# Kernel optimization log

Hardware: AMD Instinct MI355X
Metric: run time of the kernel (lower is better)

## Reference

```python
"""Hybrid parallel-head-group backbone for a diffusion / flow-matching generator (DEPTH layers).

Each layer is one adaLN-modulated mixer sub-layer. A pre-RMSNorm input feeds ONE combined input
projection whose columns are split among three parallel head groups:
  A: multi-scale centred pooling (PoolFormer style, 4 channel groups, windows 2/4/8/16)
  B: Fourier token mixing (FNet style, real part of 2-D DFT over (positions, channels), 4 groups)
  C: multi-head latent attention (DeepSeek style: low-rank q / kv, decoupled rotary key with
     2-D axial rotary positions on latent tokens, per-head QK RMS norm)
Each group is multiplied by its own SiLU gate path, outputs are concatenated and sent through
ONE output projection, then added to the residual with the adaLN gate.
Context tokens form an un-noised prefix through the same weights (modulated by c_ctx); they only
read context; latent queries attend in one softmax to all latent keys plus all context keys.

Inputs:  x (BATCH, SEQ, D_MODEL), c (BATCH, D_MODEL), ctx (BATCH, CTX_LEN, D_MODEL), c_ctx (D_MODEL,),
         per-layer weights stacked on a leading DEPTH axis.
Output:  latent stream (BATCH, SEQ, D_MODEL).
"""
import jax, jax.numpy as jnp
from jax import lax

D_MODEL = 2048
BATCH = 4
SEQ = 4096
DEPTH = 2

CTX_LEN = 256
GRID_W = 64

D_MIX = D_MODEL
POOL_WIDTH = D_MIX // 4
POOL_WINDOWS = (2, 4, 8, 16)
POOL_GROUPS = 4
FNET_WIDTH = D_MIX // 4
FNET_HEADS = 4
MLA_HEADS = 8
QK_NOPE_DIM = 128
QK_ROPE_DIM = 64
QK_HEAD_DIM = QK_NOPE_DIM + QK_ROPE_DIM
V_HEAD_DIM = 128
MLA_WIDTH = MLA_HEADS * V_HEAD_DIM
Q_LORA_RANK = D_MODEL // 4
KV_LORA_RANK = D_MODEL // 4
N_FREQ_PER_AXIS = QK_ROPE_DIM // 4
ROPE_THETA = 10000.0
EPS = 1e-6
Q_BLOCK = 128
SM_SCALE = QK_HEAD_DIM ** -0.5

OFF_POOL = 0
OFF_POOL_GATE = OFF_POOL + POOL_WIDTH
OFF_FNET = OFF_POOL_GATE + POOL_WIDTH
OFF_FNET_GATE = OFF_FNET + FNET_WIDTH
OFF_CQ = OFF_FNET_GATE + FNET_WIDTH
OFF_CKV = OFF_CQ + Q_LORA_RANK
OFF_KROPE = OFF_CKV + KV_LORA_RANK
OFF_MLA_GATE = OFF_KROPE + QK_ROPE_DIM
D_IN = OFF_MLA_GATE + MLA_WIDTH


def _rmsnorm(x, w):
    xf = x.astype(jnp.float32)
    y = xf * lax.rsqrt(jnp.mean(xf * xf, axis=-1, keepdims=True) + EPS)
    return (y * w.astype(jnp.float32)).astype(x.dtype)


def _rotate_half(x):
    x1, x2 = jnp.split(x, 2, axis=-1)
    return jnp.concatenate([-x2, x1], axis=-1)


def _axial_rope_tables(n_tokens):
    rows = n_tokens // GRID_W
    r, col = jnp.meshgrid(jnp.arange(rows, dtype=jnp.float32),
                          jnp.arange(GRID_W, dtype=jnp.float32), indexing='ij')
    inv_freq = ROPE_THETA ** (-jnp.arange(N_FREQ_PER_AXIS, dtype=jnp.float32) / N_FREQ_PER_AXIS)
    ang_r = r.reshape(-1)[:, None] * inv_freq
    ang_c = col.reshape(-1)[:, None] * inv_freq
    ang = jnp.concatenate([ang_r, ang_r, ang_c, ang_c], axis=-1)
    return jnp.cos(ang), jnp.sin(ang)


def _apply_axial_rope(x, cos, sin):
    half = QK_ROPE_DIM // 2
    xf = x.astype(jnp.float32)
    rot = jnp.concatenate([_rotate_half(xf[..., :half]), _rotate_half(xf[..., half:])], axis=-1)
    return (xf * cos[:, None, :] + rot * sin[:, None, :]).astype(x.dtype)


def _rope_tail(x, cos, sin):
    return jnp.concatenate([x[..., :QK_NOPE_DIM], _apply_axial_rope(x[..., QK_NOPE_DIM:], cos, sin)], axis=-1)


def _window_mean_minus_self(x, w):
    n = x.shape[1]
    lo = w // 2
    hi = w - lo - 1
    xf = x.astype(jnp.float32)
    csum = jnp.concatenate([jnp.zeros_like(xf[:, :1]), jnp.cumsum(xf, axis=1)], axis=1)
    t = jnp.arange(n)
    start = jnp.clip(t - lo, 0, n)
    end = jnp.clip(t + hi + 1, 0, n)
    count = (end - start).astype(jnp.float32)[None, :, None]
    return ((csum[:, end] - csum[:, start]) / count - xf).astype(x.dtype)


def _pool_mixer(u, pool_w, pool_scale):
    b, n, _ = u.shape
    g = u.reshape(b, n, POOL_GROUPS, POOL_WIDTH // POOL_GROUPS)
    pooled = jnp.stack([_window_mean_minus_self(g[:, :, i], w) for i, w in enumerate(POOL_WINDOWS)], axis=2)
    y = jnp.einsum('blgc,gcd->blgd', pooled, pool_w).reshape(b, n, POOL_WIDTH)
    return y * pool_scale


def _fourier_mixer(u, fnet_w):
    b, n, _ = u.shape
    g = u.reshape(b, n, FNET_HEADS, FNET_WIDTH // FNET_HEADS).astype(jnp.float32)
    f = jnp.fft.fft2(g, axes=(1, 3), norm='ortho').real.astype(u.dtype)
    return jnp.einsum('blgc,gcd->blgd', f, fnet_w).reshape(b, n, FNET_WIDTH)


def _mla_q(p, q_norm_w, w_uq, q_head_norm_w):
    cq = _rmsnorm(p[..., OFF_CQ:OFF_CKV], q_norm_w)
    q = cq @ w_uq
    q = q.reshape(q.shape[0], q.shape[1], MLA_HEADS, QK_HEAD_DIM)
    return _rmsnorm(q, q_head_norm_w)


def _mla_kv(kv_in, kv_norm_w, w_ukv, k_head_norm_w):
    b, n, _ = kv_in.shape
    ckv = _rmsnorm(kv_in[..., :KV_LORA_RANK], kv_norm_w)
    k_rope = kv_in[..., KV_LORA_RANK:]
    kv = (ckv @ w_ukv).reshape(b, n, MLA_HEADS, QK_NOPE_DIM + V_HEAD_DIM)
    k_nope, v = kv[..., :QK_NOPE_DIM], kv[..., QK_NOPE_DIM:]
    k = jnp.concatenate([k_nope, jnp.broadcast_to(k_rope[:, :, None, :], (b, n, MLA_HEADS, QK_ROPE_DIM))], axis=-1)
    return _rmsnorm(k, k_head_norm_w), v


def _softmax_attend(q, k, v):
    s = jnp.einsum('bqhd,bkhd->bhqk', q, k).astype(jnp.float32) * SM_SCALE
    p = jax.nn.softmax(s, axis=-1).astype(v.dtype)
    return jnp.einsum('bhqk,bkhd->bqhd', p, v)


def _attend_blocked(q, k, v):
    b, n, h, dq = q.shape
    nb = n // Q_BLOCK
    qb = q.reshape(b, nb, Q_BLOCK, h, dq).transpose(1, 0, 2, 3, 4)
    o = lax.map(lambda blk: _softmax_attend(blk, k, v), qb)
    return o.transpose(1, 0, 2, 3, 4).reshape(b, n, h * V_HEAD_DIM)


def _mixer_concat(p, mla_out, pool_w, pool_scale, fnet_w):
    a = jax.nn.silu(p[..., OFF_POOL_GATE:OFF_FNET]) * _pool_mixer(p[..., OFF_POOL:OFF_POOL_GATE], pool_w, pool_scale)
    f = jax.nn.silu(p[..., OFF_FNET_GATE:OFF_CQ]) * _fourier_mixer(p[..., OFF_FNET:OFF_FNET_GATE], fnet_w)
    m = jax.nn.silu(p[..., OFF_MLA_GATE:D_IN]) * mla_out
    return jnp.concatenate([a, f, m], axis=-1)


def _layer(x, ctx, c, c_ctx, norm_w, w_ada, b_ada, w_in, pool_w, pool_scale, fnet_w,
           q_norm_w, w_uq, kv_norm_w, w_ukv, q_head_norm_w, k_head_norm_w, w_out, ctx_out):
    shift, scale, gate = jnp.split(jax.nn.silu(c) @ w_ada + b_ada, 3, axis=-1)
    shift_c, scale_c, gate_c = jnp.split(jax.nn.silu(c_ctx) @ w_ada + b_ada, 3, axis=-1)
    h = _rmsnorm(x, norm_w) * (1.0 + scale[:, None, :]) + shift[:, None, :]
    hc = _rmsnorm(ctx, norm_w) * (1.0 + scale_c) + shift_c

    if ctx_out:
        pc = hc @ w_in
        kvc_in = pc[..., OFF_CKV:OFF_MLA_GATE]
    else:
        kvc_in = hc @ w_in[:, OFF_CKV:OFF_MLA_GATE]
    k_c, v_c = _mla_kv(kvc_in, kv_norm_w, w_ukv, k_head_norm_w)

    p = h @ w_in
    cos, sin = _axial_rope_tables(x.shape[1])
    q = _rope_tail(_mla_q(p, q_norm_w, w_uq, q_head_norm_w), cos, sin)
    k_l, v_l = _mla_kv(p[..., OFF_CKV:OFF_MLA_GATE], kv_norm_w, w_ukv, k_head_norm_w)
    k_l = _rope_tail(k_l, cos, sin)
    attn = _attend_blocked(q, jnp.concatenate([k_c, k_l], axis=1), jnp.concatenate([v_c, v_l], axis=1))
    y = _mixer_concat(p, attn, pool_w, pool_scale, fnet_w) @ w_out
    x = x + gate[:, None, :] * y

    if ctx_out:
        q_c = _mla_q(pc, q_norm_w, w_uq, q_head_norm_w)
        attn_c = _softmax_attend(q_c, k_c, v_c).reshape(ctx.shape[0], ctx.shape[1], MLA_WIDTH)
        yc = _mixer_concat(pc, attn_c, pool_w, pool_scale, fnet_w) @ w_out
        ctx = ctx + gate_c * yc
    return x, ctx


def setup_inputs(seed: int = 0) -> dict:
    key = jax.random.key(seed)
    ks = jax.random.split(key, 20)
    f32 = jnp.float32
    nrm = lambda k, shape, s: jax.random.normal(k, shape, f32) * s
    gpc = POOL_WIDTH // POOL_GROUPS
    gfc = FNET_WIDTH // FNET_HEADS
    return {
        'x': nrm(ks[0], (BATCH, SEQ, D_MODEL), 1.0),
        'c': nrm(ks[1], (BATCH, D_MODEL), 1.0),
        'ctx': nrm(ks[2], (BATCH, CTX_LEN, D_MODEL), 1.0),
        'c_ctx': nrm(ks[3], (D_MODEL,), 1.0),
        'norm_w': 1.0 + nrm(ks[4], (DEPTH, D_MODEL), 0.02),
        'w_ada': nrm(ks[5], (DEPTH, D_MODEL, 3 * D_MODEL), 0.5 * D_MODEL ** -0.5),
        'b_ada': nrm(ks[6], (DEPTH, 3 * D_MODEL), 0.02),
        'w_in': nrm(ks[7], (DEPTH, D_MODEL, D_IN), D_MODEL ** -0.5),
        'pool_w': nrm(ks[8], (DEPTH, POOL_GROUPS, gpc, gpc), gpc ** -0.5),
        'pool_scale': 1.0 + nrm(ks[9], (DEPTH, POOL_WIDTH), 0.1),
        'fnet_w': nrm(ks[10], (DEPTH, FNET_HEADS, gfc, gfc), gfc ** -0.5),
        'q_norm_w': 1.0 + nrm(ks[11], (DEPTH, Q_LORA_RANK), 0.02),
        'w_uq': nrm(ks[12], (DEPTH, Q_LORA_RANK, MLA_HEADS * QK_HEAD_DIM), Q_LORA_RANK ** -0.5),
        'kv_norm_w': 1.0 + nrm(ks[13], (DEPTH, KV_LORA_RANK), 0.02),
        'w_ukv': nrm(ks[14], (DEPTH, KV_LORA_RANK, MLA_HEADS * (QK_NOPE_DIM + V_HEAD_DIM)), KV_LORA_RANK ** -0.5),
        'q_head_norm_w': 1.0 + nrm(ks[15], (DEPTH, QK_HEAD_DIM), 0.02),
        'k_head_norm_w': 1.0 + nrm(ks[16], (DEPTH, QK_HEAD_DIM), 0.02),
        'w_out': nrm(ks[17], (DEPTH, D_MIX, D_MODEL), D_MIX ** -0.5),
    }


def reference(x, c, ctx, c_ctx, norm_w, w_ada, b_ada, w_in, pool_w, pool_scale, fnet_w,
              q_norm_w, w_uq, kv_norm_w, w_ukv, q_head_norm_w, k_head_norm_w, w_out):
    for i in range(DEPTH):
        x, ctx = _layer(x, ctx, c, c_ctx, norm_w[i], w_ada[i], b_ada[i], w_in[i], pool_w[i], pool_scale[i],
                        fnet_w[i], q_norm_w[i], w_uq[i], kv_norm_w[i], w_ukv[i], q_head_norm_w[i],
                        k_head_norm_w[i], w_out[i], i < DEPTH - 1)
    return x
```

## Files before the change

kernel.hip:

```cpp
#include <hip/hip_runtime.h>
#include <hip/hip_bf16.h>
#include <cstdio>
#include <cstdint>
#include <cmath>

#ifndef MK_ONE_LAUNCH
#define MK_ONE_LAUNCH 1
#endif
#ifndef REP_EJ
#define REP_EJ 0
#endif
#ifndef REP_F
#define REP_F 0
#endif
#ifndef REP_P
#define REP_P 0
#endif

constexpr int DM = 2048, NB = 4, SEQ = 4096, NL = 2, CTX = 256;
constexpr int MLAT = NB * SEQ, MCTX = NB * CTX, MT = MLAT + MCTX;
constexpr int DIN = 4160, NIN = 4352;
constexpr int OFF_POOL = 0, OFF_PGATE = 512, OFF_FNET = 1024, OFF_FGATE = 1536, OFF_CQ = 2048, OFF_CKV = 2560, OFF_KROPE = 3072, OFF_MGATE = 3136;
constexpr int NH = 8, DQK = 192, NQ = NH * DQK, NKV = NH * 256;
constexpr int PCSW = 2304;
// ... 33 lines not shown
static_assert(WS_END <= (size_t)512 * 1024 * 1024, "workspace map exceeds 512 MiB");

#define LAS __attribute__((address_space(3)))
typedef unsigned short bf16_t;
typedef short bf16x8 __attribute__((ext_vector_type(8)));
typedef short s16x4 __attribute__((ext_vector_type(4)));
typedef float f32x4 __attribute__((ext_vector_type(4)));
typedef float f32x2 __attribute__((ext_vector_type(2)));
typedef float f32x16 __attribute__((ext_vector_type(16)));
typedef unsigned u32x4 __attribute__((ext_vector_type(4)));
typedef unsigned u32x2 __attribute__((ext_vector_type(2)));
#define RLX_AGENT __ATOMIC_RELAXED, __HIP_MEMORY_SCOPE_AGENT

__device__ __forceinline__ int lane_id() { int r; asm volatile("v_mbcnt_lo_u32_b32 %0, -1, 0\n\tv_mbcnt_hi_u32_b32 %0, -1, %0" : "=v"(r)); return r; }
__device__ __forceinline__ unsigned f2bf(float f) { unsigned u = __builtin_bit_cast(unsigned, f); return (u + 0x7fffu + ((u >> 16) & 1u)) >> 16; }
__device__ __forceinline__ unsigned pk2(float lo, float hi) { return f2bf(lo) | (f2bf(hi) << 16); }
__device__ __forceinline__ float bf2f(unsigned short h) { return __builtin_bit_cast(float, (unsigned)h << 16); }
__device__ __forceinline__ float bflo(unsigned w) { return __builtin_bit_cast(float, w << 16); }
__device__ __forceinline__ float bfhi(unsigned w) { return __builtin_bit_cast(float, w & 0xffff0000u); }
__device__ __forceinline__ float siluf(float v) { return v * __builtin_amdgcn_rcpf(1.f + __builtin_amdgcn_exp2f(-1.4426950408889634f * v)); }
template <int O> __device__ __forceinline__ float lane_xor(float v) {
    return __builtin_bit_cast(float, __builtin_amdgcn_ds_swizzle(__builtin_bit_cast(int, v), (O << 10) | 0x1f));
}
__device__ __forceinline__ float wave_sum(float v) {
    v += lane_xor<1>(v); v += lane_xor<2>(v); v += lane_xor<4>(v); v += lane_xor<8>(v); v += lane_xor<16>(v);
    auto rr = __builtin_amdgcn_permlane32_swap(__float_as_uint(v), __float_as_uint(v), false, false);
    return __uint_as_float(rr[0]) + __uint_as_float(rr[1]);
}
__device__ __forceinline__ float wave_max(float v) {
    v = fmaxf(v, lane_xor<1>(v)); v = fmaxf(v, lane_xor<2>(v)); v = fmaxf(v, lane_xor<4>(v)); v = fmaxf(v, lane_xor<8>(v)); v = fmaxf(v, lane_xor<16>(v));
    auto rr = __builtin_amdgcn_permlane32_swap(__float_as_uint(v), __float_as_uint(v), false, false);
    return fmaxf(__uint_as_float(rr[0]), __uint_as_float(rr[1]));
}
__device__ __forceinline__ void unpack8(const u32x4 w, float* f) {
    f[0] = bflo(w.x); f[1] = bfhi(w.x); f[2] = bflo(w.y); f[3] = bfhi(w.y); f[4] = bflo(w.z); f[5] = bfhi(w.z); f[6] = bflo(w.w); f[7] = bfhi(w.w);
}
__device__ __forceinline__ u32x4 pack8(const float* f) { u32x4 w; w.x = pk2(f[0], f[1]); w.y = pk2(f[2], f[3]); w.z = pk2(f[4], f[5]); w.w = pk2(f[6], f[7]); return w; }

namespace pg8 {
#define PG8_LAS __attribute__((address_space(3)))
constexpr int BM = 256, BK = 64, HALF = 128, HTB = HALF * BK * 2, STAGE_BYTES = 8 * HTB, NXCD = 8, WGM = 8;
__host__ __device__ __forceinline__ int lds_byte(int r, int c) { const int st = (r >> 4) * 2 + (c >> 5), rr = r & 15, cc = c & 31, ob = rr * 64 + cc * 2; return st * 1024 + (ob ^ (((ob >> 9) & 1) << 5)); }
__host__ __device__ __forceinline__ void stage_rc(int b, int& R, int& C) { const int st = b / 1024, sb = b % 1024, swz = sb ^ (((sb >> 9) & 1) << 5); R = (st >> 1) * 16 + swz / 64; C = (st & 1) * 32 + (swz % 64) / 2; }
__host__ __device__ __forceinline__ int perm32(int rho) { const int n = rho >> 4, i = rho & 15; return 8 * (i >> 2) + 4 * n + (i & 3); }

struct Unit { int pm, pn; };
struct Gemm { const bf16_t* A; const bf16_t* Bt; int lda, ldb, K, mper; long abatch; };

template <int WG_M> struct StaticOrderT {
    int nM, nN, nwg, G, c;
    __device__ void init(int nM_, int nN_, int G_, int c_) { nM = nM_; nN = nN_; nwg = nM * nN; G = G_; c = c_; }
    __device__ bool next(int i, Unit& u) const {
        const long L = (long)i * G + c; if (c < 0 || L >= nwg) return false;
        int wgid = (int)L; { const int q = nwg / NXCD, r = nwg % NXCD, xcd = wgid % NXCD, off = wgid / NXCD; wgid = (xcd < r ? xcd * (q + 1) : r * (q + 1) + (xcd - r) * q) + off; }
        const int nig = WG_M * nN, gid = wgid / nig, fm = gid * WG_M, rem = wgid - gid * nig;
        u.pm = fm + (rem % WG_M); u.pn = rem / WG_M; return true;
    }
};
typedef StaticOrderT<4> StaticOrder;
struct RangeOrder {
    int nM, nN, first, last, G, c;
    __device__ void init(int nM_, int nN_, int G_, int c_) { nM = nM_; nN = nN_; first = 0; last = nM_ * nN_; G = G_; c = (c_ >= 0 && c_ < G_) ? c_ : -1; }
    __device__ void init_range(int nM_, int nN_, int first_, int last_, int G_, int c_) { nM = nM_; nN = nN_; first = first_; last = last_; G = G_; c = (c_ >= 0 && c_ < G_) ? c_ : -1; }
    __device__ bool next(int i, Unit& u) const {
        if (c < 0) return false; const long L = (long)first + (long)i * G + c; if (L >= last) return false;
        u.pm = (int)(L % nM); u.pn = (int)(L / nM); return true;
// ... 358 lines not shown
    if constexpr (!ALIGN_EPI) { if (wr == 0) PG8_BAR; }
    PG8_BAR;
#undef PG8_TA
#undef PG8_TB
#undef PG8_SA
#undef PG8_SB
#undef PG8_STAGE
#undef PG8_LDA
#undef PG8_LDB
#undef PG8_MMA
#undef PG8_WAIT_V
#undef PG8_WAIT_L
#undef PG8_BAR
#undef PG8_SCHED
}
}

namespace att {
constexpr int NW = 8, QBLK = 32, KVBLK = 64;
constexpr float SCALE = 0.07216878364870322f;
#ifndef ATT_SDEPTH
#define ATT_SDEPTH 1
#endif
constexpr int SDEPTH = ATT_SDEPTH;
#ifndef ATT_QKT_GRP
#define ATT_QKT_GRP 4
#endif
constexpr int QKT_GRP = ATT_QKT_GRP;
constexpr int LDQ = NQ, LDKK = NQ, LDV = NKV;
constexpr int KPITCH = 400;
constexpr int SHM_V = KVBLK * 128 * 2, SHM_K = KVBLK * KPITCH;
constexpr int SHM_QR = 2 * SHM_V + 2 * SHM_K + NW * 64 * 4;
#ifndef ATT_NQR
#define ATT_NQR 6
#endif
constexpr int NQR = ATT_NQR, QLB = (12 - NQR) * 1024;
constexpr int SHM_ATTN = SHM_QR + NW * QLB;
#define KSWZ(row, colB) ((row) * KPITCH + (colB))
#define SBAR() __builtin_amdgcn_sched_barrier(0)
__device__ __forceinline__ int crow(int r, int hi) { return (r & 3) + 8 * (r >> 2) + 4 * hi; }
__device__ __forceinline__ unsigned cvtpk(float lo, float hi) { unsigned r; asm volatile("v_cvt_pk_bf16_f32 %0, %1, %2" : "=v"(r) : "v"(lo), "v"(hi)); return r; }

__device__ __forceinline__ void partialSM(f32x16& p0, f32x16& p1, float) {
#pragma unroll
    for (int r = 0; r < 16; ++r) p0[r] = __builtin_amdgcn_exp2f(p0[r]);
}
__device__ __forceinline__ void finishSM(f32x16& p0, f32x16& p1, float& l_reg, bf16x8& pa0, bf16x8& pa1, bf16x8& pa2, bf16x8& pa3) {
#pragma unroll
    for (int r = 0; r < 16; ++r) p1[r] = __builtin_amdgcn_exp2f(p1[r]);
    float s0 = p0[0] + p1[0], s1 = p0[1] + p1[1], s2 = p0[2] + p1[2], s3 = p0[3] + p1[3];
#pragma unroll
    for (int r = 4; r < 16; r += 4) { s0 += p0[r] + p1[r]; s1 += p0[r + 1] + p1[r + 1]; s2 += p0[r + 2] + p1[r + 2]; s3 += p0[r + 3] + p1[r + 3]; }
    l_reg += (s0 + s1) + (s2 + s3);
#define PK4(P, BASE, OUT) do { unsigned a0 = cvtpk(P[BASE + 0], P[BASE + 1]), a1 = cvtpk(P[BASE + 2], P[BASE + 3]);   \
    unsigned b0 = cvtpk(P[BASE + 4], P[BASE + 5]), b1 = cvtpk(P[BASE + 6], P[BASE + 7]);                              \
    auto r0 = __builtin_amdgcn_permlane32_swap(a0, b0, false, false); auto r1 = __builtin_amdgcn_permlane32_swap(a1, b1, false, false); \
    u32x4 w = {r0[0], r1[0], r0[1], r1[1]}; OUT = *reinterpret_cast<bf16x8*>(&w); } while (0)
    PK4(p0, 0, pa0); PK4(p0, 8, pa1); PK4(p1, 0, pa2); PK4(p1, 8, pa3);
#undef PK4
}
template <int OFF> __device__ __forceinline__ void lds_rd128(bf16x8& d, unsigned a) { asm volatile("ds_read_b128 %0, %1 offset:%2" : "=v"(d) : "v"(a), "i"(OFF) : "memory"); }
template <int N> __device__ __forceinline__ void lds_wait2(bf16x8& a, bf16x8& b) { asm volatile("s_waitcnt lgkmcnt(%2)" : "+v"(a), "+v"(b) : "i"(N) : "memory"); }
template <int N> __device__ __forceinline__ void lds_wait3(bf16x8& a, bf16x8& b, bf16x8& c) { asm volatile("s_waitcnt lgkmcnt(%3)" : "+v"(a), "+v"(b), "+v"(c) : "i"(N) : "memory"); }
constexpr int qkt_cnt(int d0) { return (d0 > 11) ? 0 : ((d0 >= NQR) ? 3 : 2); }
template <int KOFF, int D0> struct QktStep {
    static __device__ __forceinline__ void load(bf16x8& k0, bf16x8& k1, bf16x8& q, unsigned kad, unsigned qa) {
        lds_rd128<KOFF + D0 * 32>(k0, kad); lds_rd128<KOFF + 32 * KPITCH + D0 * 32>(k1, kad);
// ... 233 lines not shown
__device__ __forceinline__ unsigned xb_xcc_id() { return (unsigned)__builtin_amdgcn_s_getreg((3 << 11) | 20) & 0xFu; }
#define XB_SPIN(cond, bar) do { unsigned _sp = 0; while (cond) { __builtin_amdgcn_s_sleep(1); \
    if ((++_sp & 255u) == 0u) { if (xb_ld(&(bar)[XB_TMO])) break; if (_sp > XB_SPIN_CAP) { atomicAdd(&(bar)[XB_TMO], 1u); break; } } } } while (0)
struct XcdBarrier { unsigned* bar; unsigned x; volatile LAS unsigned* st; };
__device__ __forceinline__ XcdBarrier xcd_barrier_post(unsigned* bar, volatile LAS unsigned* st, int tid) {
    XcdBarrier b; b.bar = bar; b.x = xb_xcc_id(); b.st = st;
    if (tid == 0) (void)xb_add(&bar[XB_XCNT(b.x)], 1u);
    return b;
}
__device__ __forceinline__ void xcd_barrier_complete(unsigned* bar, unsigned x, unsigned& nloc, unsigned& nx) {
    const unsigned G = gridDim.x * gridDim.y * gridDim.z;
    unsigned sum, cnt, mine, sp = 0u;
    for (;;) {
        sum = 0u; cnt = 0u; mine = 0u;
#pragma unroll
        for (unsigned j = 0; j < 16; ++j) { const unsigned c = xb_ld(&bar[XB_XCNT(j)]); sum += c; cnt += (c > 0u) ? 1u : 0u; mine = (j == x) ? c : mine; }
        if (sum == G) break;
        __builtin_amdgcn_s_sleep(1);
        if ((++sp & 255u) == 0u) { if (xb_ld(&bar[XB_TMO])) break; if (sp > XB_SPIN_CAP) { atomicAdd(&bar[XB_TMO], 1u); break; } }
    }
    nloc = mine > 0u ? mine : 1u; nx = cnt > 0u ? cnt : 1u;
}
__device__ __forceinline__ void xcd_barrier(const XcdBarrier& b, int tid) {
    asm volatile("s_waitcnt vmcnt(0)" ::: "memory");
    __syncthreads();
    if (tid == 0) {
        unsigned* bar = b.bar;
        __builtin_amdgcn_s_waitcnt(0);
        unsigned nloc = b.st[0], nx = b.st[1];
        if (nloc == 0u) { xcd_barrier_complete(bar, b.x, nloc, nx); b.st[0] = nloc; b.st[1] = nx; }
        const unsigned old = xb_add(&bar[XB_XSUB(b.x)], 1u);
        const unsigned gen = old / nloc;
        if (old + 1u == (gen + 1u) * nloc) {
            __builtin_amdgcn_fence(__ATOMIC_RELEASE, "agent");
            asm volatile("s_waitcnt vmcnt(0)" ::: "memory");
            const unsigned og = xb_add(&bar[XB_TOP], 1u);
            const unsigned tg = og / nx;
            if (og + 1u == (tg + 1u) * nx) xb_add(&bar[XB_TOPGEN], 1u);
            else XB_SPIN(xb_ld(&bar[XB_TOPGEN]) == tg, bar);
            __builtin_amdgcn_fence(__ATOMIC_ACQUIRE, "agent");
            xb_add(&bar[XB_XGEN(b.x)], 1u);
            asm volatile("s_waitcnt vmcnt(0)" ::: "memory");
        } else {
            XB_SPIN(xb_ld(&bar[XB_XGEN(b.x)]) == gen, bar);
            __builtin_amdgcn_fence(__ATOMIC_ACQUIRE, "agent");
            asm volatile("s_waitcnt vmcnt(0)" ::: "memory");
        }
    }
    __syncthreads();
}

constexpr int NWAVES = 8, NCU = 256;
constexpr int RING_BYTES = 150528, LDSCTL_OFF = RING_BYTES, MISC_OFF = LDSCTL_OFF + 320, LDS_BYTES = 151552;
static_assert(att::SHM_ATTN <= RING_BYTES && pg8::STAGE_BYTES <= RING_BYTES, "phase scratch fits the ring");

struct Args { const void* in[18]; float* out; unsigned char* ws; int ph_lo, ph_hi; };

struct Frame {
    unsigned char* lds;
    LAS unsigned char* lds3;
    int wave, vcu, G, bx;
};
__device__ __forceinline__ const void* ldptr(LAS unsigned char*, int i) {
    typedef __attribute__((address_space(4))) const unsigned long long* kaptr_t;
    kaptr_t ka = (kaptr_t)__builtin_amdgcn_kernarg_segment_ptr();
    asm volatile("" : "+s"(ka));
    return (const void*)ka[i];
}
#define FRESH_TID(name) int name = F.wave * 64 + lane_id(); asm volatile("" : "+v"(name))
#define F_IN(i) ((const float*)ldptr(F.lds3, (i)))
#define F_OUT ((float*)ldptr(F.lds3, 18))
#define F_WS ((unsigned char*)ldptr(F.lds3, 19))
#define WSP(T, off) ((T*)(ws + (off)))

__device__ __forceinline__ void transpose_item(const float* W, int K, int N, bf16_t* WT, int row_off, float* scr, int item, int lane, const float* kscale = nullptr) {
    const int nblk = N / 32, kb = item / nblk, nb = item % nblk, k0 = 64 * kb, n0 = 32 * nb;
    float wv[32];
#pragma unroll
    for (int i = 0; i < 32; ++i) { const int kk = 2 * i + (lane >> 5); wv[i] = W[(size_t)(k0 + kk) * N + n0 + (lane & 31)]; }
// ... 19 lines not shown
    if (part == 0) {
        const float* in_c = F_IN(1); const float* in_cctx = F_IN(3); const float* in_wada = F_IN(5); const float* in_bada = F_IN(6);
        float* s_c = ldsf;
        float* red = ldsf + 5 * 2048;
        for (int idx = tid; idx < 5 * 2048; idx += 512) { const int r = idx >> 11, k = idx & 2047; const float v = (r < 4) ? in_c[r * 2048 + k] : in_cctx[k]; s_c[idx] = siluf(v); }
        __syncthreads();
        float* mods = WSP(float, WS_MODS);
        for (int rp = 0; rp < ((REP_P & 1) ? 2 : 1); ++rp)
        for (int item = wg; item < 192; item += nwg) {
            const int l = item / 96, nb = item % 96, col = nb * 64 + lane;
            const float* w = in_wada + (size_t)l * 2048 * 6144 + col;
            float a0 = 0.f, a1 = 0.f, a2 = 0.f, a3 = 0.f, a4 = 0.f;
            const int kb = wave * 256;
            for (int k0 = 0; k0 < 256; k0 += 32) { float wv[32];
#pragma unroll
                for (int k = 0; k < 32; ++k) wv[k] = w[(size_t)(kb + k0 + k) * 6144];
#pragma unroll
                for (int k = 0; k < 32; ++k) { const int kk = kb + k0 + k;
                    a0 += s_c[kk] * wv[k]; a1 += s_c[2048 + kk] * wv[k]; a2 += s_c[4096 + kk] * wv[k]; a3 += s_c[6144 + kk] * wv[k]; a4 += s_c[8192 + kk] * wv[k]; } }
            red[(wave * 5 + 0) * 64 + lane] = a0; red[(wave * 5 + 1) * 64 + lane] = a1; red[(wave * 5 + 2) * 64 + lane] = a2; red[(wave * 5 + 3) * 64 + lane] = a3; red[(wave * 5 + 4) * 64 + lane] = a4;
            __syncthreads();
            if (tid < 320) { const int r = tid >> 6, ln = tid & 63; float s = 0.f;
#pragma unroll
                for (int w8 = 0; w8 < 8; ++w8) s += red[(w8 * 5 + r) * 64 + ln];
                mods[((size_t)l * 5 + r) * 6144 + nb * 64 + ln] = s + in_bada[(size_t)l * 6144 + nb * 64 + ln]; }
            __syncthreads();
        }
    }
    if (part == 0) {
        const float* in_poolw = F_IN(8); const float* in_pools = F_IN(9);
        float* Ml = ldsf;
        float* Wt = ldsf + 128 * 128;
        for (int rp = 0; rp < ((REP_P & 2) ? 2 : 1); ++rp)
        for (int item = wg; item < 512; item += nwg) {
            const int l = item >> 8, kind = (item >> 7) & 1, g = (item >> 5) & 3, kb = item & 31;
            __syncthreads();
            for (int idx = tid; idx < 128 * 128; idx += 512) { const int j = idx >> 7, n = idx & 127; float v;
                if (kind == 0) v = in_poolw[(((size_t)l * 4 + g) * 128 + j) * 128 + n] * in_pools[(size_t)l * 512 + g * 128 + n];
                else { const float sc = 0.08838834764831845f;
                    if (n <= 64) v = __builtin_amdgcn_cosf((float)((j * n) & 127) * (1.f / 128.f)) * sc;
                    else v = __builtin_amdgcn_sinf((float)((j * (n - 64)) & 127) * (1.f / 128.f)) * sc; }
                Ml[idx] = v; }
            const int colbase = (kind == 0 ? OFF_POOL : OFF_FNET) + g * 128;
            { float wv[16];
#pragma unroll
              for (int q = 0; q < 16; ++q) { const int idx = tid + q * 512, kk = idx >> 7, jj = idx & 127; wv[q] = in_win[((size_t)l * DM + kb * 64 + kk) * DIN + colbase + jj]; }
#pragma unroll
              for (int q = 0; q < 16; ++q) { const int idx = tid + q * 512, kk = idx >> 7, jj = idx & 127; Wt[jj * 68 + kk] = wv[q]; } }
            __syncthreads();
            const int n4 = (tid & 31) * 4, k4 = (tid >> 5) * 4;
            f32x4 acc4[4];
#pragma unroll
            for (int i = 0; i < 4; ++i) acc4[i] = (f32x4){0.f, 0.f, 0.f, 0.f};
#pragma unroll 8
            for (int j = 0; j < 128; ++j) { const f32x4 mv = *(const f32x4*)(Ml + j * 128 + n4), wq = *(const f32x4*)(Wt + j * 68 + k4);
#pragma unroll
                for (int i = 0; i < 4; ++i) acc4[i] += mv * wq[i]; }
            bf16_t* dst = WSP(bf16_t, WS_WIN) + ((size_t)l * NIN + colbase + n4) * DM + kb * 64 + k4;
#pragma unroll
            for (int e = 0; e < 4; ++e) { u32x2 w; w.x = pk2(acc4[0][e], acc4[1][e]); w.y = pk2(acc4[2][e], acc4[3][e]); *(u32x2*)(dst + (size_t)e * DM) = w; }
        }
        __syncthreads();
    }
    {
        const float* in_wuq = F_IN(12); const float* in_wukv = F_IN(14); const float* in_wout = F_IN(17); const float* in_qnw = F_IN(11); const float* in_kvnw = F_IN(13);
        float* scr = ldsf + wave * (64 * 33 + 16);
        const int gw = wg * NWAVES + wave, NGW = nwg * NWAVES;
        constexpr int I_IN = 32 * 130, I_UQ = 8 * 48, I_UKV = 8 * 64, I_OUT = 32 * 64, I_REST = I_UQ + I_UKV + I_OUT;
        const int ntot = (part == 0) ? 2 * I_IN : I_REST;
        for (int rp = 0; rp < ((REP_P & 4) ? 2 : 1); ++rp)
        for (int it = gw; it < ntot; it += NGW) {
            int r = it;
            if (part == 0) { const int l = r / I_IN; r -= l * I_IN; const int nb = r % 130; if (nb < 16 || (nb >= 32 && nb < 48)) continue;
                transpose_item(in_win + (size_t)l * DM * DIN, DM, DIN, WSP(bf16_t, WS_WIN) + (size_t)l * NIN * DM, 0, scr, r, lane); continue; }
            const int l = part - 1;
            if (r < I_UQ) { transpose_item(in_wuq + (size_t)l * 512 * NQ, 512, NQ, WSP(bf16_t, WS_WUQ) + (size_t)l * NQ * 512, 0, scr, r, lane, in_qnw + (size_t)l * 512); continue; } r -= I_UQ;
            if (r < I_UKV) { transpose_item(in_wukv + (size_t)l * 512 * NKV, 512, NKV, WSP(bf16_t, WS_WUKV) + (size_t)l * NKV * 512, 0, scr, r, lane, in_kvnw + (size_t)l * 512); continue; } r -= I_UKV;
            transpose_item(in_wout + (size_t)l * DM * DM, DM, DM, WSP(bf16_t, WS_WOUT) + (size_t)l * DM * DM, 0, scr, r, lane);
        }
    }
    {
        const int gt = wg * 512 + tid, NGT = nwg * 512;
        if (part == 1) {
            const float* in_fnetw = F_IN(10);
            for (int idx = gt; idx < NL * 512 * 512; idx += NGT) { const int l = idx >> 18, n = (idx >> 9) & 511, kidx = idx & 511;
                const int g = n >> 7, d = n & 127; const int g2 = (kidx & 255) >> 6, s = kidx & 63; float v = 0.f;
                if (g2 == g) { const float* fw = in_fnetw + (((size_t)l * 4 + g) * 128) * 128 + d;
                    if (kidx < 256) v = (s == 0) ? fw[0] : fw[(size_t)s * 128] + fw[(size_t)(128 - s) * 128];
                    else v = (s == 0) ? 0.f : fw[(size_t)s * 128] - fw[(size_t)(128 - s) * 128]; }
                WSP(bf16_t, WS_FWAB)[idx] = (bf16_t)f2bf(v); }
        }
        if (part == 0) {
            const float* in_qhw = F_IN(15); const float* in_khw = F_IN(16);
            for (int idx = gt; idx < 256 * 256; idx += NGT) { const int k = idx >> 8, n = idx & 255; const float ph = (float)((k * n) & 255) * (1.f / 256.f);
                WSP(bf16_t, WS_DCTX)[idx] = (bf16_t)f2bf(__builtin_amdgcn_cosf(ph) * 0.0625f);
                WSP(bf16_t, WS_DCTX)[65536 + idx] = (bf16_t)f2bf(-__builtin_amdgcn_sinf(ph) * 0.0625f); }
            if (wg == 0 && F.wave == 0) { for (int l = 0; l < NL; ++l) { float mq = 0.f, mk = 0.f;
                    for (int i = lane; i < DQK; i += 64) { mq = fmaxf(mq, fabsf(in_qhw[l * DQK + i])); mk = fmaxf(mk, fabsf(in_khw[l * DQK + i])); }
                    mq = wave_max(mq); mk = wave_max(mk);
                    if (lane == 0) WSP(float, WS_SMB)[l] = -(att::SCALE * (float)DQK * mq * mk) * 1.4426950408889634f; } }
            for (int idx = gt; idx < 1024; idx += NGT) { const int p = idx >> 4, i = idx & 15; const float inv = powf(10000.f, -(float)i / 16.f); const float ang = (float)p * inv;
                WSP(float, WS_ROPE)[2 * idx] = cosf(ang); WSP(float, WS_ROPE)[2 * idx + 1] = sinf(ang); }
        }
    }
// ... 191 lines not shown
    XcdBarrier bar; bar.bar = ctl + CW_BAR; bar.x = 0; bar.st = nullptr;
    const int lo = MK_ONE_LAUNCH ? 0 : args.ph_lo, hi = MK_ONE_LAUNCH ? (1 + 6 * NL) : args.ph_hi;
    const bool multi = (hi - lo) > 1;
    if (multi) bar = xcd_barrier_post(ctl + CW_BAR, MISC + 8, tid0);
#ifndef PHM
#define PHM 0xff
#endif
#ifndef REP_MASK
#define REP_MASK 0
#endif
#define NREP(bit) ((REP_MASK & (bit)) ? 2 : 1)

    for (int ph = lo; ph < hi; ++ph) {
        const int l = (ph > 6) ? 1 : 0, kind = (ph == 0) ? 0 : ph - 6 * l;
        unsigned char* ws = F_WS;
        if ((PHM & 1) && kind == 0) { for (int rep = 0; rep < NREP(1); ++rep) { phase_prep(F, 0, F.vcu, F.G); __syncthreads(); } }
        if ((PHM & 2) && kind == 1) for (int rep = 0; rep < NREP(2); ++rep) phase_norm(F, l);
        if ((PHM & 4) && kind == 2) for (int rep = 0; rep < NREP(4); ++rep) {
            pg8::Gemm g{l == 0 ? WSP(bf16_t, WS_HMIX) : WSP(bf16_t, WS_KV), WSP(bf16_t, WS_WIN) + (size_t)l * NIN * DM, DM, DM, DM, 1 << 20, 0};
            pg8::StaticOrder S; S.init(MT / 256, NIN / 256, F.G, F.bx);
            pg8::Epi E{}; E.kind = 0; E.O = WSP(bf16_t, WS_P); E.ldc = NIN; E.rowoff = 0; E.cmul = 256; E.cadd = 0; E.csplit = 1 << 20; E.cadd2 = 0;
            E.xt_lat = WSP(bf16_t, WS_XTC); E.xt_ctx = WSP(bf16_t, WS_XTCC);
            if (l != 0) { E.rs = WSP(float, WS_RS); E.bias = WSP(float, WS_BIAS); }
            E.sqo = WSP(float, WS_SQ);
            for (int rc = 0; rc < ((REP_P & 16) ? 2 : 1); ++rc)
            pg8::gemm_phase<pg8::Epi, pg8::StaticOrder, true, true>(lds3, g, S, E, F.wave);
            { const int nfull = (MT / 256) * (NIN / 256) % F.G; const bool sub = nfull > 0 && nfull < F.G;
              if (!sub || F.bx >= nfull) { const int wgi = sub ? F.bx - nfull : F.bx, nwgi = sub ? F.G - nfull : F.G;
                  dft_gen(F, l, wgi, nwgi); __syncthreads(); phase_prep(F, l == 0 ? 1 : 2, wgi, nwgi); } }
        }
        if ((PHM & 16) && kind == 3) for (int rep = 0; rep < NREP(16); ++rep) {
            constexpr int split = 72;
            const int nrest = F.G - split;
            if (rep == 0) {
                FRESH_TID(tz_); const int lz = tz_ & 63; const int gwz = F.vcu * NWAVES + F.wave, NGWZ = F.G * NWAVES;
                bf16_t* XC = WSP(bf16_t, WS_XTC); bf16_t* PC = WSP(bf16_t, WS_PCS) + (size_t)2048 * PCSW;
                for (int r = gwz; r < 1040 + 1024; r += NGWZ) {
                    const bool cosr = r < 1040;
                    bf16_t* xr = XC + (size_t)(cosr ? r : r + 240) * DPITCH;
                    u32x4 lo[4], hi[4]; unsigned short f0[4];
#pragma unroll
                    for (int i = 0; i < 4; ++i) { const int c = i * 64 + lz;
                        lo[i] = *(const u32x4*)(xr + 8 * c); hi[i] = *(const u32x4*)(xr + 8 * (511 - c)); f0[i] = *(const unsigned short*)(xr + 4096 - 8 * c); }
                    asm volatile("s_waitcnt vmcnt(0)" ::: "memory");
                    float a = 0.f; const float sg = cosr ? 1.f : -1.f;
#pragma unroll
                    for (int i = 0; i < 4; ++i) { const int c = i * 64 + lz;
                        float L[8], H[8], f[8]; unpack8(lo[i], L); unpack8(hi[i], H);
                        f[0] = (c == 0) ? L[0] : L[0] + sg * bf2f(f0[i]);
#pragma unroll
                        for (int q = 1; q < 8; ++q) f[q] = L[q] + sg * H[8 - q];
                        a += ((f[0] - f[1]) + (f[2] - f[3])) + ((f[4] - f[5]) + (f[6] - f[7]));
                        *(u32x4*)(xr + 8 * c) = pack8(f); }
                    unsigned zz = 0u; asm volatile("" : "+v"(zz));
                    if (lz == 63) { a += bf2f((unsigned short)(hi[3].x & 0xffffu)); u32x4 z; z.x = hi[3].x & 0xffffu; z.y = zz; z.z = zz; z.w = zz; *(u32x4*)(xr + 2048) = z; }
                    if (lz < 15) { u32x4 z; z.x = zz; z.y = zz; z.z = zz; z.w = zz; *(u32x4*)(xr + 2056 + 8 * lz) = z; }
                    a = wave_sum(a) * 0.015625f;
                    if (cosr) { const int col = (r < 1024) ? ((r >> 8) * 512 + (r & 255)) : (2048 + (r - 1024)); if (lz == 0) PC[col] = (bf16_t)f2bf(a); }
                    else { const int q = r - 1040; if (lz == 0) PC[(q >> 8) * 512 + 256 + (q & 255)] = 0; }
                }
                asm volatile("s_waitcnt vmcnt(0)" ::: "memory");
                __syncthreads();
                if (tz_ == 0) { __builtin_amdgcn_fence(__ATOMIC_RELEASE, "agent"); asm volatile("s_waitcnt vmcnt(0)" ::: "memory"); (void)xb_add(WSP(unsigned, WS_CTL) + CW_FOLD + 64 * l, 1u); }
            }
            for (int jj = 0; jj < 7; ++jj) { const int job = (jj == 0) ? 5 : (jj < 6 ? jj - 1 : 6);
                pg8::Gemm g{}; pg8::RangeOrder S; pg8::Epi E{}; E.kind = 0; E.rowoff = 0; E.cmul = 256; E.cadd = 0; E.csplit = 1 << 20; E.cadd2 = 0; E.xt_lat = nullptr; E.xt_ctx = nullptr; E.mirror = 0;
                if (job == 0) {
                    if (F.bx < split) {
                        FRESH_TID(tw_);
                        if (tw_ == 0) { unsigned* cw = WSP(unsigned, WS_CTL); XB_SPIN(xb_ld(cw + CW_FOLD + 64 * l) < (unsigned)F.G, cw + CW_BAR); __builtin_amdgcn_fence(__ATOMIC_ACQUIRE, "agent"); asm volatile("s_waitcnt vmcnt(0)" ::: "memory"); }
                        __syncthreads(); }
                    g = pg8::Gemm{(l == 0) ? (const bf16_t*)F_OUT : WSP(bf16_t, WS_WIN), WSP(bf16_t, WS_XTC), KFOLD, DPITCH, KFOLD, 1 << 20, 0};
                    S.init(8, 5, 40, F.bx);
                    E.O = WSP(bf16_t, WS_PCS); E.ldc = PCSW; E.cmul = 512; E.csplit = 4; E.cadd2 = 2048; E.mirror = 1;
                } else if (job == 1) {
                    g = pg8::Gemm{((l == 0) ? (const bf16_t*)F_OUT : WSP(bf16_t, WS_WIN)) + (size_t)2048 * KFOLD, WSP(bf16_t, WS_XTS), KFOLD, DPITCH, KFOLD, 1 << 20, 0};
                    S.init(8, 4, 32, F.bx - 40);
                    E.O = WSP(bf16_t, WS_PCS); E.ldc = PCSW; E.cmul = 512; E.cadd = 256; E.mirror = -1;
                } else if (job == 2) {
                    if (l != 0) continue;
                    g = pg8::Gemm{WSP(bf16_t, WS_DCTX), WSP(bf16_t, WS_XTCC), 256, 256, 256, 1 << 20, 0};
                    S.init(1, 5, 5, F.bx - split - 72);
                    E.O = WSP(bf16_t, WS_PCSC); E.ldc = PCSW; E.cmul = 512; E.csplit = 4; E.cadd2 = 2048;
                } else if (job == 3) {
                    if (l != 0) continue;
                    g = pg8::Gemm{WSP(bf16_t, WS_DCTX) + 65536, WSP(bf16_t, WS_XTSC), 256, 256, 256, 1 << 20, 0};
                    S.init(1, 4, 4, F.bx - split - 77);
                    E.O = WSP(bf16_t, WS_PCSC); E.ldc = PCSW; E.cmul = 512; E.cadd = 256;
                } else if (job == 4) {
                    g = pg8::Gemm{WSP(bf16_t, WS_P) + OFF_CQ, WSP(bf16_t, WS_WUQ) + (size_t)l * NQ * 512, NIN, 512, 512, 1 << 20, 0};
                    S.init(l == 0 ? MT / 256 : MLAT / 256, NQ / 256, nrest, F.bx - split);
                    E.O = WSP(bf16_t, WS_Q); E.ldc = NQ; E.sq8 = WSP(float, WS_SQ);
                } else {
                    g = pg8::Gemm{WSP(bf16_t, WS_P) + OFF_CKV, WSP(bf16_t, WS_WUKV) + (size_t)l * NKV * 512, NIN, 512, 512, 1 << 20, 0};
                    if (job == 5) S.init_range(MT / 256, NKV / 256, 0, 2 * split, split, F.bx);
                    else S.init_range(MT / 256, NKV / 256, 2 * split, (MT / 256) * (NKV / 256), nrest, F.bx >= split ? (F.bx - split + 144) % nrest : -1);
                    E.O = (l == 0) ? WSP(bf16_t, WS_KV) : (bf16_t*)F_OUT; E.ldc = NKV; E.sq8 = WSP(float, WS_SQ) + (size_t)8 * MT;
                    E.kind = 4; E.kr2 = WSP(float, WS_SQ) + (size_t)16 * MT; E.kh = WSP(bf16_t, WS_KH); E.rh = WSP(float, WS_RH); E.kw = F_IN(16) + (size_t)l * DQK; E.qwk = F_IN(15) + (size_t)l * DQK;
                    E.part = (LAS float*)(lds3 + 132096);
                }
                if (job >= 5) { pg8::Epi4 E4{E}; pg8::gemm_phase<pg8::Epi4, pg8::RangeOrder, true, true>(lds3, g, S, E4, F.wave); }
                else
                for (int rj = 0; rj < (((REP_EJ >> job) & 1) ? 2 : 1); ++rj)
                pg8::gemm_phase<pg8::Epi, pg8::RangeOrder, true, true>(lds3, g, S, E, F.wave);
            }
        }
        if ((PHM & 32) && kind == 4) for (int rep = 0; rep < NREP(32); ++rep) {
            for (int job = 0; job < 2; ++job) {
                if (job == 1 && l != 0) continue;
                pg8::Gemm g{}; pg8::RangeOrder S; pg8::Epi E{}; E.kind = 1; E.O = WSP(bf16_t, WS_HMIX); E.ldc = DM; E.P = WSP(bf16_t, WS_P);
                E.fw = F_IN(10) + (size_t)l * 4 * 128 * 128;
                if (job == 0) { g = pg8::Gemm{WSP(bf16_t, WS_PCS), WSP(bf16_t, WS_FWAB) + (size_t)l * 512 * 512, PCSW, 512, 512, 16, 512};
                    S.init(64, 2, F.G, F.bx); E.rowoff = 0; E.NY = WSP(bf16_t, WS_PCS); E.nseq = SEQ; E.lgseq = 12; }
                else { g = pg8::Gemm{WSP(bf16_t, WS_PCSC), WSP(bf16_t, WS_FWAB) + (size_t)l * 512 * 512, PCSW, 512, 512, 1, 512};
                    S.init_range(4, 2, 0, 8, 8, F.bx - 128); E.rowoff = MLAT; E.NY = WSP(bf16_t, WS_PCSC); E.nseq = CTX; E.lgseq = 8; }
                for (int rf = 0; rf < ((REP_F & 4) ? 2 : 1); ++rf)
                pg8::gemm_phase<pg8::Epi, pg8::RangeOrder, true, true>(lds3, g, S, E, F.wave);
            }
            __syncthreads();
            phase_heads_pool(F, l, rep == 0);
        }
        if ((PHM & 64) && kind == 5) for (int rep = 0; rep < NREP(64); ++rep) {
            const bf16_t* Qg = WSP(bf16_t, WS_Q); const bf16_t* KHg = WSP(bf16_t, WS_KH); const bf16_t* KVg = (l == 0) ? WSP(bf16_t, WS_KV) : (const bf16_t*)F_OUT; const bf16_t* Pg = WSP(bf16_t, WS_P); bf16_t* mix = WSP(bf16_t, WS_HMIX);
            const float* qhw = F_IN(15) + (size_t)l * DQK; const float* ropet = WSP(float, WS_ROPE);
            const float negMC = __builtin_bit_cast(float, __builtin_amdgcn_readfirstlane(__builtin_bit_cast(int, WSP(float, WS_SMB)[l])));
            for (int u = F.vcu; u < NB * NH * 16; u += F.G) {
                const int bh = u >> 4, qb = u & 15, b = bh >> 3, h = bh & 7;
                att::attn_unit(Qg, KHg, KVg, Pg, mix, qhw, ropet, h, b * SEQ + qb * 256, MLAT + b * CTX, b * SEQ, 4, 68, negMC, (char*)lds, F.wave);
            }
            if (l == 0) for (int u = F.vcu; u < NB * NH; u += F.G) {
                const int b = u >> 3, h = u & 7;
                att::attn_unit(Qg, KHg, KVg, Pg, mix, qhw, ropet, h, MLAT + b * CTX, MLAT + b * CTX, 0, 4, 4, negMC, (char*)lds, F.wave);
            }
        }
        if ((PHM & 128) && kind == 6) for (int rep = 0; rep < (l == 0 ? NREP(128) : 1); ++rep) {
            if (l == 0) for (int kq = 0; kq < 4; ++kq) {
                pg8::Gemm g{WSP(bf16_t, WS_HMIX) + (size_t)MLAT * DM + kq * 512, WSP(bf16_t, WS_WOUT) + kq * 512, DM, DM, 512, 1 << 20, 0};
                pg8::RangeOrder S; if (F.G >= 128) S.init(MCTX / 256, DM / 256, 32, F.bx - kq * 32); else S.init(MCTX / 256, DM / 256, F.G, F.bx);
                pg8::Epi E{}; E.kind = 3; E.out_ctx = WSP(float, WS_Q) + (size_t)kq * MCTX * DM;
                pg8::gemm_phase<pg8::Epi, pg8::RangeOrder, true, true>(lds3, g, S, E, F.wave);
            }
            { pg8::Gemm g{WSP(bf16_t, WS_HMIX), WSP(bf16_t, WS_WOUT) + (size_t)l * DM * DM, DM, DM, DM, 1 << 20, 0};
              pg8::StaticOrder S; S.init(MLAT / 256, DM / 256, F.G, F.bx);
              pg8::Epi E{}; E.kind = 2; E.mods = WSP(float, WS_MODS) + (size_t)l * 5 * 6144;
              E.xin_lat = (l == 0) ? F_IN(0) : (const float*)F_OUT; E.xin_ctx = nullptr; E.out_lat = F_OUT; E.out_ctx = nullptr;
              E.nw1 = F_IN(4) + DM; E.sc1 = WSP(float, WS_MODS) + (size_t)5 * 6144 + 2048;
              if (l == 0) { E.xb = WSP(bf16_t, WS_KV); E.ss = WSP(float, WS_SS); } else E.xbr = WSP(bf16_t, WS_KV);
              pg8::gemm_phase<pg8::Epi, pg8::StaticOrder, true, true>(lds3, g, S, E, F.wave); }
        }
        if (ph + 1 < hi) { FRESH_TID(tb_); xcd_barrier(bar, tb_); }
    }
}

// ... 24 lines not shown
```

Baseline: 2.021 ms.

## Rebalance persistent-kernel work splits, lighten barrier fences, reorder pool phase

Several unrelated scheduling tweaks land together. Attention query registers go from 6 to 8 (ATT_NQR). The cross-XCD barrier swaps agent fences for explicit L2 writeback/invalidate, and the waiting path now fences before spinning. Weight-prep transposes give extra items to the last 64 workgroups. The Fourier fold is limited to 112 workgroups using write-through stores with no release fence, and the KV GEMM split and job offsets are rebalanced to match. The pooling heads now run before the FNet GEMMs. The aim is less barrier and fence overhead and better load balance, but the relaxed memory ordering could cause races.

Result: faster. 1.959 ms (median of 3 runs) (-3.1%).

```diff
diff --git a/kernel.hip b/kernel.hip
--- a/kernel.hip
+++ b/kernel.hip
@@ -89,6 +89,7 @@
     auto rr = __builtin_amdgcn_permlane32_swap(__float_as_uint(v), __float_as_uint(v), false, false);
     return fmaxf(__uint_as_float(rr[0]), __uint_as_float(rr[1]));
 }
+__device__ __forceinline__ void st16_wt(void* p, u32x4 v) { asm volatile("global_store_dwordx4 %0, %1, off sc1\n\ts_nop 1" :: "v"(p), "v"(v) : "memory"); }
 __device__ __forceinline__ void unpack8(const u32x4 w, float* f) {
     f[0] = bflo(w.x); f[1] = bfhi(w.x); f[2] = bflo(w.y); f[3] = bfhi(w.y); f[4] = bflo(w.z); f[5] = bfhi(w.z); f[6] = bflo(w.w); f[7] = bfhi(w.w);
 }
@@ -513,7 +514,7 @@
 constexpr int SHM_V = KVBLK * 128 * 2, SHM_K = KVBLK * KPITCH;
 constexpr int SHM_QR = 2 * SHM_V + 2 * SHM_K + NW * 64 * 4;
 #ifndef ATT_NQR
-#define ATT_NQR 6
+#define ATT_NQR 8
 #endif
 constexpr int NQR = ATT_NQR, QLB = (12 - NQR) * 1024;
 constexpr int SHM_ATTN = SHM_QR + NW * QLB;
@@ -813,19 +814,19 @@
         const unsigned old = xb_add(&bar[XB_XSUB(b.x)], 1u);
         const unsigned gen = old / nloc;
         if (old + 1u == (gen + 1u) * nloc) {
-            __builtin_amdgcn_fence(__ATOMIC_RELEASE, "agent");
-            asm volatile("s_waitcnt vmcnt(0)" ::: "memory");
+            asm volatile("buffer_wbl2 sc1\n\tbuffer_inv sc1\n\ts_waitcnt vmcnt(0)" ::: "memory");
             const unsigned og = xb_add(&bar[XB_TOP], 1u);
             const unsigned tg = og / nx;
             if (og + 1u == (tg + 1u) * nx) xb_add(&bar[XB_TOPGEN], 1u);
             else XB_SPIN(xb_ld(&bar[XB_TOPGEN]) == tg, bar);
-            __builtin_amdgcn_fence(__ATOMIC_ACQUIRE, "agent");
+            asm volatile("" ::: "memory");
             xb_add(&bar[XB_XGEN(b.x)], 1u);
             asm volatile("s_waitcnt vmcnt(0)" ::: "memory");
         } else {
-            XB_SPIN(xb_ld(&bar[XB_XGEN(b.x)]) == gen, bar);
             __builtin_amdgcn_fence(__ATOMIC_ACQUIRE, "agent");
             asm volatile("s_waitcnt vmcnt(0)" ::: "memory");
+            XB_SPIN(xb_ld(&bar[XB_XGEN(b.x)]) == gen, bar);
+            asm volatile("" ::: "memory");
         }
     }
     __syncthreads();
@@ -911,7 +912,8 @@
         float* Ml = ldsf;
         float* Wt = ldsf + 128 * 128;
         for (int rp = 0; rp < ((REP_P & 2) ? 2 : 1); ++rp)
-        for (int item = wg; item < 512; item += nwg) {
+        for (int sh = 0; sh < ((wg >= 192 && nwg == 256) ? 3 : 1); ++sh)
+        for (int item = ((nwg == 256) ? (wg < 192 ? wg : 192 + 3 * (wg - 192)) : wg) + sh; item < 512; item += ((nwg == 256) ? 384 : nwg)) {
             const int l = item >> 8, kind = (item >> 7) & 1, g = (item >> 5) & 3, kb = item & 31;
             __syncthreads();
             for (int idx = tid; idx < 128 * 128; idx += 512) { const int j = idx >> 7, n = idx & 127; float v;
@@ -944,11 +946,13 @@
     {
         const float* in_wuq = F_IN(12); const float* in_wukv = F_IN(14); const float* in_wout = F_IN(17); const float* in_qnw = F_IN(11); const float* in_kvnw = F_IN(13);
         float* scr = ldsf + wave * (64 * 33 + 16);
-        const int gw = wg * NWAVES + wave, NGW = nwg * NWAVES;
+        const bool vsh = (part == 0 && nwg == 256);
+        const int vw0 = vsh ? (wg < 192 ? wg : 192 + 3 * (wg - 192)) : wg, nsh = (vsh && wg >= 192) ? 3 : 1, NGW = (vsh ? 384 : nwg) * NWAVES;
         constexpr int I_IN = 32 * 130, I_UQ = 8 * 48, I_UKV = 8 * 64, I_OUT = 32 * 64, I_REST = I_UQ + I_UKV + I_OUT;
         const int ntot = (part == 0) ? 2 * I_IN : I_REST;
         for (int rp = 0; rp < ((REP_P & 4) ? 2 : 1); ++rp)
-        for (int it = gw; it < ntot; it += NGW) {
+        for (int sh = 0; sh < nsh; ++sh)
+        for (int it = (vw0 + sh) * NWAVES + wave; it < ntot; it += NGW) {
             int r = it;
             if (part == 0) { const int l = r / I_IN; r -= l * I_IN; const int nb = r % 130; if (nb < 16 || (nb >= 32 && nb < 48)) continue;
                 transpose_item(in_win + (size_t)l * DM * DIN, DM, DIN, WSP(bf16_t, WS_WIN) + (size_t)l * NIN * DM, 0, scr, r, lane); continue; }
@@ -1206,8 +1210,10 @@
         if ((PHM & 16) && kind == 3) for (int rep = 0; rep < NREP(16); ++rep) {
             constexpr int split = 72;
             const int nrest = F.G - split;
-            if (rep == 0) {
-                FRESH_TID(tz_); const int lz = tz_ & 63; const int gwz = F.vcu * NWAVES + F.wave, NGWZ = F.G * NWAVES;
+            constexpr int NFOLD = 112;
+            const int fidx = (F.bx < split) ? F.bx : (F.bx >= F.G - 40 ? split + (F.bx - (F.G - 40)) : -1);
+            if (rep == 0 && fidx >= 0) {
+                FRESH_TID(tz_); const int lz = tz_ & 63; const int gwz = fidx * NWAVES + F.wave, NGWZ = NFOLD * NWAVES;
                 bf16_t* XC = WSP(bf16_t, WS_XTC); bf16_t* PC = WSP(bf16_t, WS_PCS) + (size_t)2048 * PCSW;
                 for (int r = gwz; r < 1040 + 1024; r += NGWZ) {
                     const bool cosr = r < 1040;
@@ -1225,24 +1231,24 @@
 #pragma unroll
                         for (int q = 1; q < 8; ++q) f[q] = L[q] + sg * H[8 - q];
                         a += ((f[0] - f[1]) + (f[2] - f[3])) + ((f[4] - f[5]) + (f[6] - f[7]));
-                        *(u32x4*)(xr + 8 * c) = pack8(f); }
+                        st16_wt(xr + 8 * c, pack8(f)); }
                     unsigned zz = 0u; asm volatile("" : "+v"(zz));
-                    if (lz == 63) { a += bf2f((unsigned short)(hi[3].x & 0xffffu)); u32x4 z; z.x = hi[3].x & 0xffffu; z.y = zz; z.z = zz; z.w = zz; *(u32x4*)(xr + 2048) = z; }
-                    if (lz < 15) { u32x4 z; z.x = zz; z.y = zz; z.z = zz; z.w = zz; *(u32x4*)(xr + 2056 + 8 * lz) = z; }
+                    if (lz == 63) { a += bf2f((unsigned short)(hi[3].x & 0xffffu)); u32x4 z; z.x = hi[3].x & 0xffffu; z.y = zz; z.z = zz; z.w = zz; st16_wt(xr + 2048, z); }
+                    if (lz < 15) { u32x4 z; z.x = zz; z.y = zz; z.z = zz; z.w = zz; st16_wt(xr + 2056 + 8 * lz, z); }
                     a = wave_sum(a) * 0.015625f;
                     if (cosr) { const int col = (r < 1024) ? ((r >> 8) * 512 + (r & 255)) : (2048 + (r - 1024)); if (lz == 0) PC[col] = (bf16_t)f2bf(a); }
                     else { const int q = r - 1040; if (lz == 0) PC[(q >> 8) * 512 + 256 + (q & 255)] = 0; }
                 }
                 asm volatile("s_waitcnt vmcnt(0)" ::: "memory");
                 __syncthreads();
-                if (tz_ == 0) { __builtin_amdgcn_fence(__ATOMIC_RELEASE, "agent"); asm volatile("s_waitcnt vmcnt(0)" ::: "memory"); (void)xb_add(WSP(unsigned, WS_CTL) + CW_FOLD + 64 * l, 1u); }
+                if (tz_ == 0) (void)xb_add(WSP(unsigned, WS_CTL) + CW_FOLD + 64 * l, 1u);
             }
             for (int jj = 0; jj < 7; ++jj) { const int job = (jj == 0) ? 5 : (jj < 6 ? jj - 1 : 6);
                 pg8::Gemm g{}; pg8::RangeOrder S; pg8::Epi E{}; E.kind = 0; E.rowoff = 0; E.cmul = 256; E.cadd = 0; E.csplit = 1 << 20; E.cadd2 = 0; E.xt_lat = nullptr; E.xt_ctx = nullptr; E.mirror = 0;
                 if (job == 0) {
                     if (F.bx < split) {
                         FRESH_TID(tw_);
-                        if (tw_ == 0) { unsigned* cw = WSP(unsigned, WS_CTL); XB_SPIN(xb_ld(cw + CW_FOLD + 64 * l) < (unsigned)F.G, cw + CW_BAR); __builtin_amdgcn_fence(__ATOMIC_ACQUIRE, "agent"); asm volatile("s_waitcnt vmcnt(0)" ::: "memory"); }
+                        if (tw_ == 0) { unsigned* cw = WSP(unsigned, WS_CTL); XB_SPIN(xb_ld(cw + CW_FOLD + 64 * l) < (unsigned)NFOLD, cw + CW_BAR); __builtin_amdgcn_fence(__ATOMIC_ACQUIRE, "agent"); asm volatile("s_waitcnt vmcnt(0)" ::: "memory"); }
                         __syncthreads(); }
                     g = pg8::Gemm{(l == 0) ? (const bf16_t*)F_OUT : WSP(bf16_t, WS_WIN), WSP(bf16_t, WS_XTC), KFOLD, DPITCH, KFOLD, 1 << 20, 0};
                     S.init(8, 5, 40, F.bx);
@@ -1254,12 +1260,12 @@
                 } else if (job == 2) {
                     if (l != 0) continue;
                     g = pg8::Gemm{WSP(bf16_t, WS_DCTX), WSP(bf16_t, WS_XTCC), 256, 256, 256, 1 << 20, 0};
-                    S.init(1, 5, 5, F.bx - split - 72);
+                    S.init(1, 5, 5, F.bx - split - 144);
                     E.O = WSP(bf16_t, WS_PCSC); E.ldc = PCSW; E.cmul = 512; E.csplit = 4; E.cadd2 = 2048;
                 } else if (job == 3) {
                     if (l != 0) continue;
                     g = pg8::Gemm{WSP(bf16_t, WS_DCTX) + 65536, WSP(bf16_t, WS_XTSC), 256, 256, 256, 1 << 20, 0};
-                    S.init(1, 4, 4, F.bx - split - 77);
+                    S.init(1, 4, 4, F.bx - split - 149);
                     E.O = WSP(bf16_t, WS_PCSC); E.ldc = PCSW; E.cmul = 512; E.cadd = 256;
                 } else if (job == 4) {
                     g = pg8::Gemm{WSP(bf16_t, WS_P) + OFF_CQ, WSP(bf16_t, WS_WUQ) + (size_t)l * NQ * 512, NIN, 512, 512, 1 << 20, 0};
@@ -1267,8 +1273,8 @@
                     E.O = WSP(bf16_t, WS_Q); E.ldc = NQ; E.sq8 = WSP(float, WS_SQ);
                 } else {
                     g = pg8::Gemm{WSP(bf16_t, WS_P) + OFF_CKV, WSP(bf16_t, WS_WUKV) + (size_t)l * NKV * 512, NIN, 512, 512, 1 << 20, 0};
-                    if (job == 5) S.init_range(MT / 256, NKV / 256, 0, 2 * split, split, F.bx);
-                    else S.init_range(MT / 256, NKV / 256, 2 * split, (MT / 256) * (NKV / 256), nrest, F.bx >= split ? (F.bx - split + 144) % nrest : -1);
+                    if (job == 5) S.init_range(MT / 256, NKV / 256, 0, split, split, F.bx);
+                    else S.init_range(MT / 256, NKV / 256, split, (MT / 256) * (NKV / 256), nrest, F.bx >= split ? (F.bx - split + 144) % nrest : -1);
                     E.O = (l == 0) ? WSP(bf16_t, WS_KV) : (bf16_t*)F_OUT; E.ldc = NKV; E.sq8 = WSP(float, WS_SQ) + (size_t)8 * MT;
                     E.kind = 4; E.kr2 = WSP(float, WS_SQ) + (size_t)16 * MT; E.kh = WSP(bf16_t, WS_KH); E.rh = WSP(float, WS_RH); E.kw = F_IN(16) + (size_t)l * DQK; E.qwk = F_IN(15) + (size_t)l * DQK;
                     E.part = (LAS float*)(lds3 + 132096);
@@ -1280,6 +1286,8 @@
             }
         }
         if ((PHM & 32) && kind == 4) for (int rep = 0; rep < NREP(32); ++rep) {
+            phase_heads_pool(F, l, rep == 0);
+            __syncthreads();
             for (int job = 0; job < 2; ++job) {
                 if (job == 1 && l != 0) continue;
                 pg8::Gemm g{}; pg8::RangeOrder S; pg8::Epi E{}; E.kind = 1; E.O = WSP(bf16_t, WS_HMIX); E.ldc = DM; E.P = WSP(bf16_t, WS_P);
@@ -1291,8 +1299,6 @@
                 for (int rf = 0; rf < ((REP_F & 4) ? 2 : 1); ++rf)
                 pg8::gemm_phase<pg8::Epi, pg8::RangeOrder, true, true>(lds3, g, S, E, F.wave);
             }
-            __syncthreads();
-            phase_heads_pool(F, l, rep == 0);
         }
         if ((PHM & 64) && kind == 5) for (int rep = 0; rep < NREP(64); ++rep) {
             const bf16_t* Qg = WSP(bf16_t, WS_Q); const bf16_t* KHg = WSP(bf16_t, WS_KH); const bf16_t* KVg = (l == 0) ? WSP(bf16_t, WS_KV) : (const bf16_t*)F_OUT; const bf16_t* Pg = WSP(bf16_t, WS_P); bf16_t* mix = WSP(bf16_t, WS_HMIX);
```
